# Optimization experiments

Measured on AMD Instinct MI355X. Metric: run time of the kernel, lower is better.

## Reference

```python
import jax, jax.numpy as jnp
from jax import lax
import numpy as np

D_MODEL = 1024
BATCH = 2
SEQ = 8192
DEPTH = 1
DEC_BATCH = 128
DEC_SEQ = 8
PAST_LEN = 2048
PAGE_SIZE = 128

D_MIX = D_MODEL
HG_HEADS = 8
HG_DK = 64
HG_DV = 64
HG_QK = HG_HEADS * HG_DK
HG_WIDTH = HG_HEADS * HG_DV
HG_CHUNK = 64
SB_HEADS = 8
SB_DH = 64
SB_WIDTH = SB_HEADS * SB_DH
SB_QBLOCK = 128
SB_SCALE = SB_DH ** -0.5
SB_BIAS_INIT = -7.0
N_MEM = 256
CA_HEADS = 4
CA_DH = D_MODEL // CA_HEADS
D_FF = 2816
CONV_W = 3
RMS_EPS = 1e-6
D_IN = 2 * HG_QK + 2 * HG_WIDTH + 3 * SB_WIDTH


def rmsnorm(x, g):
    xf = x.astype(jnp.float32)
    y = xf * lax.rsqrt(jnp.mean(xf * xf, axis=-1, keepdims=True) + RMS_EPS)
    return (y * g.astype(jnp.float32)).astype(x.dtype)


def hgrn2_recurrence(q, logf, k, v, s0, chunk):
    n, t, h, dk = q.shape
    dv = v.shape[-1]
    nc = t // chunk

    def to_chunks(a):
        return a.reshape(n, nc, chunk, h, a.shape[-1]).transpose(1, 0, 2, 3, 4)

    causal = jnp.tril(jnp.ones((chunk, chunk), dtype=bool))[None, :, :, None, None]

    def step(s, inp):
        qc, lfc, kc, vc = inp
        b = jnp.cumsum(lfc, axis=1)
        o_inter = jnp.einsum('nthk,nhkv->nthv', qc * jnp.exp(b), s)
        diff = jnp.where(causal, b[:, :, None] - b[:, None, :], 0.0)
        decay = jnp.where(causal, jnp.exp(diff), 0.0)
        att = jnp.einsum('nthk,ntshk,nshk->nhts', qc, decay, kc)
        o_intra = jnp.einsum('nhts,nshv->nthv', att, vc)
        b_last = b[:, -1]
        s_new = jnp.exp(b_last)[..., None] * s + jnp.einsum(
            'nshk,nshv->nhkv', kc * jnp.exp(b_last[:, None] - b), vc)
        return s_new, o_inter + o_intra

    s_t, o = lax.scan(step, s0, (to_chunks(q), to_chunks(logf), to_chunks(k), to_chunks(v)))
    return o.transpose(1, 0, 2, 3, 4).reshape(n, t, h, dv), s_t


def sb_attend(q, k, v, bias, q_pos, k_pos):
    z = jnp.einsum('nqhd,nkhd->nhqk', q.astype(jnp.float32), k.astype(jnp.float32)) * SB_SCALE
    z = z + bias.astype(jnp.float32)[None, :, None, None]
    strict = (k_pos[None, :] < q_pos[:, None])[None, None]
    c = jnp.where(strict, jax.nn.log_sigmoid(-z), 0.0)
    later = lax.cumsum(c, axis=3, reverse=True) - c
    a = jnp.where(strict, jnp.exp(jax.nn.log_sigmoid(z) + later), 0.0)
    return jnp.einsum('nhqk,nkhd->nqhd', a, v.astype(jnp.float32))


def stick_breaking(q, k, v, bias, q_offset):
    n, t, h, d = q.shape
    qb = min(SB_QBLOCK, t)
    nb = t // qb
    k_pos = jnp.arange(k.shape[1])

    def one_block(i):
        q_blk = lax.dynamic_slice_in_dim(q, i * qb, qb, axis=1)
        q_pos = q_offset + i * qb + jnp.arange(qb)
        return sb_attend(q_blk, k, v, bias, q_pos, k_pos)

    o = lax.map(one_block, jnp.arange(nb))
    return o.transpose(1, 0, 2, 3, 4).reshape(n, t, h, d)


def token_mix(h, p, lb, s0, past_k, past_v, chunk):
    n, t, _ = h.shape
    f32 = jnp.float32
    proj = h @ p['w_in']
    sizes = [HG_QK, HG_QK, HG_WIDTH, HG_WIDTH, SB_WIDTH, SB_WIDTH, SB_WIDTH]
    cuts = [int(c) for c in np.cumsum(sizes)[:-1]]
    hq, hf, hi, hgate, sq, sk, sv = jnp.split(proj, cuts, axis=-1)
    q = hq.reshape(n, t, HG_HEADS, HG_DK).astype(f32)
    f = lb + (1.0 - lb) * jax.nn.sigmoid(hf.reshape(n, t, HG_HEADS, HG_DK).astype(f32))
    vin = hi.reshape(n, t, HG_HEADS, HG_DV).astype(f32)
    o_hg, s_t = hgrn2_recurrence(q, jnp.log(f), 1.0 - f, vin, s0.astype(f32), chunk)
    o_hg = o_hg * lax.rsqrt(jnp.mean(o_hg * o_hg, axis=-1, keepdims=True) + RMS_EPS)
    o_hg = o_hg.reshape(n, t, HG_WIDTH) * p['hg_norm'].astype(f32) * jax.nn.silu(hgate.astype(f32))
    qs = sq.reshape(n, t, SB_HEADS, SB_DH)
    ks = sk.reshape(n, t, SB_HEADS, SB_DH)
    vs = sv.reshape(n, t, SB_HEADS, SB_DH)
    if past_k is None:
        keys, vals, offset = ks, vs, 0
    else:
        keys = jnp.concatenate([past_k.astype(ks.dtype), ks], axis=1)
        vals = jnp.concatenate([past_v.astype(vs.dtype), vs], axis=1)
        offset = past_k.shape[1]
    o_sb = stick_breaking(qs, keys, vals, p['sb_bias'], offset).reshape(n, t, SB_WIDTH)
    mixed = jnp.concatenate([o_hg, o_sb], axis=-1).astype(h.dtype) @ p['w_o']
    return mixed, s_t, ks, vs


def cross_attend(h, mk, mv, p):
    n, t, _ = h.shape
    q = (h @ p['w_cq']).reshape(n, t, CA_HEADS, CA_DH)
    s = jnp.einsum('nthd,nmhd->nhtm', q.astype(jnp.float32), mk.astype(jnp.float32)) * (CA_DH ** -0.5)
    pr = jax.nn.softmax(s, axis=-1)
    o = jnp.einsum('nhtm,nmhd->nthd', pr, mv.astype(jnp.float32))
    return o.reshape(n, t, CA_HEADS * CA_DH).astype(h.dtype) @ p['w_co']


def conv_ffn(h, p, buf):
    t = h.shape[1]
    u = h @ p['w_up']
    ext = jnp.concatenate([buf.astype(u.dtype), u], axis=1)
    c = p['conv_b'] + sum(p['conv_w'][j] * ext[:, j:j + t] for j in range(CONV_W))
    gate, val = jnp.split(c, 2, axis=-1)
    y = (jax.nn.gelu(gate, approximate=True) * val) @ p['w_down']
    return y, ext[:, t:]


def layer_forward(x, p, lb, s0, past_k, past_v, buf, mk, mv, chunk):
    mixed, s_t, k_new, v_new = token_mix(rmsnorm(x, p['g_mix_pre']), p, lb, s0, past_k, past_v, chunk)
    x = x + rmsnorm(mixed, p['g_mix_post'])
    x = x + rmsnorm(cross_attend(rmsnorm(x, p['g_ca_pre']), mk, mv, p), p['g_ca_post'])
    y, buf_new = conv_ffn(rmsnorm(x, p['g_ffn_pre']), p, buf)
    x = x + rmsnorm(y, p['g_ffn_post'])
    return x, s_t, k_new, v_new, buf_new


def memory_kv(mem, g, w_ck, w_cv):
    n = mem.shape[0]
    mn = rmsnorm(mem, g)
    mk = (mn @ w_ck).reshape(n, N_MEM, CA_HEADS, CA_DH)
    mv = (mn @ w_cv).reshape(n, N_MEM, CA_HEADS, CA_DH)
    return mk, mv


def setup_inputs(seed: int = 0) -> dict:
    key = jax.random.key(seed)
    ks = jax.random.split(key, 32)
    f32 = jnp.float32

    def nrm(k, shape, scale):
        return jax.random.normal(k, shape, f32) * scale

    def gain(k, shape):
        return 1.0 + 0.1 * jax.random.normal(k, shape, f32)

    n_pages = PAST_LEN // PAGE_SIZE
    n_pool = (DEC_BATCH * n_pages * 5) // 4
    perm = jax.random.permutation(ks[0], n_pool)
    page_table = perm[:DEC_BATCH * n_pages].reshape(DEC_BATCH, n_pages).astype(jnp.int32)
    return {
        'x_prompt': nrm(ks[1], (BATCH, SEQ, D_MODEL), 1.0),
        'x_sample': nrm(ks[2], (DEC_BATCH, DEC_SEQ, D_MODEL), 1.0),
        'cache_sb_k': nrm(ks[3], (DEPTH, n_pool, PAGE_SIZE, SB_HEADS, SB_DH), 1.0),
        'cache_sb_v': nrm(ks[4], (DEPTH, n_pool, PAGE_SIZE, SB_HEADS, SB_DH), 1.0),
        'state_hgrn': nrm(ks[5], (DEPTH, DEC_BATCH, HG_HEADS, HG_DK, HG_DV), 0.5),
        'state_ffn_conv': nrm(ks[6], (DEPTH, DEC_BATCH, CONV_W - 1, 2 * D_FF), 1.0),
        'cache_mem_k': nrm(ks[7], (DEPTH, DEC_BATCH, N_MEM, CA_HEADS, CA_DH), 1.0),
        'cache_mem_v': nrm(ks[8], (DEPTH, DEC_BATCH, N_MEM, CA_HEADS, CA_DH), 1.0),
        'page_table': page_table,
        'mem_prompt': nrm(ks[9], (BATCH, N_MEM, D_MODEL), 1.0),
        'w_in': nrm(ks[10], (DEPTH, D_MODEL, D_IN), D_MODEL ** -0.5),
        'hg_norm': gain(ks[11], (DEPTH, HG_WIDTH)),
        'hg_lb': nrm(ks[12], (DEPTH + 1, HG_QK), 0.5),
        'sb_bias': SB_BIAS_INIT + nrm(ks[29], (DEPTH, SB_HEADS), 0.5),
        'w_o': nrm(ks[13], (DEPTH, D_MIX, D_MODEL), D_MIX ** -0.5),
        'g_mix_pre': gain(ks[14], (DEPTH, D_MODEL)),
        'g_mix_post': gain(ks[15], (DEPTH, D_MODEL)),
        'g_ca_pre': gain(ks[16], (DEPTH, D_MODEL)),
        'g_ca_post': gain(ks[17], (DEPTH, D_MODEL)),
        'g_mem': gain(ks[18], (DEPTH, D_MODEL)),
        'w_cq': nrm(ks[19], (DEPTH, D_MODEL, D_MODEL), D_MODEL ** -0.5),
        'w_ck': nrm(ks[20], (DEPTH, D_MODEL, D_MODEL), D_MODEL ** -0.5),
        'w_cv': nrm(ks[21], (DEPTH, D_MODEL, D_MODEL), D_MODEL ** -0.5),
        'w_co': nrm(ks[22], (DEPTH, D_MODEL, D_MODEL), D_MODEL ** -0.5),
        'g_ffn_pre': gain(ks[23], (DEPTH, D_MODEL)),
        'g_ffn_post': gain(ks[24], (DEPTH, D_MODEL)),
        'w_up': nrm(ks[25], (DEPTH, D_MODEL, 2 * D_FF), D_MODEL ** -0.5),
        'conv_w': nrm(ks[26], (DEPTH, CONV_W, 2 * D_FF), CONV_W ** -0.5),
        'conv_b': nrm(ks[27], (DEPTH, 2 * D_FF), 0.01),
        'w_down': nrm(ks[28], (DEPTH, D_FF, D_MODEL), D_FF ** -0.5),
    }


def reference(x_prompt, x_sample, cache_sb_k, cache_sb_v, state_hgrn, state_ffn_conv,
              cache_mem_k, cache_mem_v, page_table, mem_prompt,
              w_in, hg_norm, hg_lb, sb_bias, w_o, g_mix_pre, g_mix_post, g_ca_pre, g_ca_post, g_mem,
              w_cq, w_ck, w_cv, w_co, g_ffn_pre, g_ffn_post, w_up, conv_w, conv_b, w_down):
    n_prompt, seq_len, _ = x_prompt.shape
    n_dec, dec_len, _ = x_sample.shape
    n_pages = page_table.shape[1]
    past_len = n_pages * PAGE_SIZE
    lower_bounds = jnp.cumsum(jax.nn.softmax(hg_lb.astype(jnp.float32), axis=0), axis=0)

    yp, ys = x_prompt, x_sample
    kp_l, vp_l, sp_l, bp_l, mkp_l, mvp_l = [], [], [], [], [], []
    ks_l, vs_l, ss_l, bs_l = [], [], [], []
    for l in range(DEPTH):
        p = {'w_in': w_in[l], 'hg_norm': hg_norm[l], 'sb_bias': sb_bias[l], 'w_o': w_o[l],
             'g_mix_pre': g_mix_pre[l], 'g_mix_post': g_mix_post[l],
             'g_ca_pre': g_ca_pre[l], 'g_ca_post': g_ca_post[l],
             'w_cq': w_cq[l], 'w_co': w_co[l],
             'g_ffn_pre': g_ffn_pre[l], 'g_ffn_post': g_ffn_post[l],
             'w_up': w_up[l], 'conv_w': conv_w[l], 'conv_b': conv_b[l], 'w_down': w_down[l]}
        lb = lower_bounds[l].reshape(HG_HEADS, HG_DK)

        mk_p, mv_p = memory_kv(mem_prompt, g_mem[l], w_ck[l], w_cv[l])
        s0_p = jnp.zeros((n_prompt, HG_HEADS, HG_DK, HG_DV), jnp.float32)
        buf_p = jnp.zeros((n_prompt, CONV_W - 1, 2 * D_FF), x_prompt.dtype)
        yp, s_p, k_p, v_p, nb_p = layer_forward(yp, p, lb, s0_p, None, None, buf_p,
                                                mk_p, mv_p, min(HG_CHUNK, seq_len))

        past_k = cache_sb_k[l][page_table].reshape(n_dec, past_len, SB_HEADS, SB_DH)
        past_v = cache_sb_v[l][page_table].reshape(n_dec, past_len, SB_HEADS, SB_DH)
        ys, s_s, k_s, v_s, nb_s = layer_forward(ys, p, lb, state_hgrn[l], past_k, past_v,
                                                state_ffn_conv[l], cache_mem_k[l], cache_mem_v[l],
                                                dec_len)

        kp_l.append(k_p); vp_l.append(v_p); sp_l.append(s_p); bp_l.append(nb_p)
        mkp_l.append(mk_p); mvp_l.append(mv_p)
        ks_l.append(k_s); vs_l.append(v_s); ss_l.append(s_s); bs_l.append(nb_s)

    return (yp, ys,
            jnp.stack(kp_l), jnp.stack(vp_l), jnp.stack(sp_l), jnp.stack(bp_l),
            jnp.stack(mkp_l), jnp.stack(mvp_l),
            jnp.stack(ks_l), jnp.stack(vs_l), jnp.stack(ss_l), jnp.stack(bs_l))
```

## Files before the change

kernel.hip:

```cpp
#include <hip/hip_runtime.h>
#include <cstdio>
#include <cstdint>
namespace pg8 {
#define PG8_LAS __attribute__((address_space(3)))
typedef unsigned short bf16_t;
typedef short bf16x8 __attribute__((ext_vector_type(8)));
typedef float f32x4 __attribute__((ext_vector_type(4)));
typedef unsigned u32x4 __attribute__((ext_vector_type(4)));
constexpr int BM = 256, BK = 64, HALF = 128, HTB = HALF * BK * 2  , STAGE_BYTES = 8 * HTB, NXCD = 8, WGM = 8;

__host__ __device__ __forceinline__ int lds_byte(int r, int c) { const int st = (r >> 4) * 2 + (c >> 5), rr = r & 15, cc = c & 31, ob = rr * 64 + cc * 2; return st * 1024 + (ob ^ (((ob >> 9) & 1) << 5)); }
__host__ __device__ __forceinline__ void stage_rc(int b, int& R, int& C) { const int st = b / 1024, sb = b % 1024, swz = sb ^ (((sb >> 9) & 1) << 5); R = (st >> 1) * 16 + swz / 64; C = (st & 1) * 32 + (swz % 64) / 2; }
__host__ __device__ __forceinline__ int perm32(int rho) { const int n = rho >> 4, i = rho & 15; return 8 * (i >> 2) + 4 * n + (i & 3); }

struct Unit { int pm, pn; };
struct Gemm { const bf16_t* A; const bf16_t* Bt; int M, N, K; };

struct StaticOrder {
    int nM, nN, nwg, G, c;
    __host__ __device__ void init(int M, int N, int G_, int c_) { nM = M / BM; nN = N / BM; nwg = nM * nN; G = G_; c = c_; }
    __host__ __device__ bool next(int i, Unit& u) const {
        const long L = (long)i * G + c; if (L >= nwg) return false;
        int wgid = (int)L; { const int q = nwg / NXCD, r = nwg % NXCD, xcd = wgid % NXCD, off = wgid / NXCD; wgid = (xcd < r ? xcd * (q + 1) : r * (q + 1) + (xcd - r) * q) + off; }
        const int nig = WGM * nN, gid = wgid / nig, fm = gid * WGM, gsz = (nM - fm) < WGM ? (nM - fm) : WGM;
// ... 398 lines not shown
__device__ __forceinline__ bf16x8s cat8(s16x4 lo, s16x4 hi) { return (bf16x8s){lo[0], lo[1], lo[2], lo[3], hi[0], hi[1], hi[2], hi[3]}; }
__device__ __forceinline__ f32x4 mfma16(bf16x8s a, bf16x8s b, f32x4 c) { return __builtin_amdgcn_mfma_f32_16x16x32_bf16(a, b, c, 0, 0, 0); }
__device__ __forceinline__ void hg_stage_v(const bf16* VH, int r0, int h, LAS bf16* Vt, int lane) {
#pragma unroll
    for (int it = 0; it < 8; ++it) { const int row = it * 8 + (lane >> 3), ch = lane & 7; const v4u w = *(const v4u*)(VH + (size_t)(r0 + row) * HW + h * HD + ch * 8); *(LAS v4u*)(Vt + row * HRS + ch * 8) = w; }
}
__device__ __forceinline__ void hgrn_h1(const Ctx& C, int cid) {
    const float* LF = (const float*)(C.ws + WS_LF); const bf16* VH = (const bf16*)(C.ws + WS_VH);
    float* UCT = (float*)(C.ws + WS_UCT); float* DC = (float*)(C.ws + WS_DC);
    const int lane = C.lane, i = lane & 15, g = lane >> 4;
    const int chain = cid >> 7, ci = cid & 127, b = chain >> 3, h = chain & 7, r0 = b * SEQ + ci * 64;
    LAS bf16* Vt = (LAS bf16*)(C.lds + RING_OFF + C.wave * 18432); LAS bf16* Kt = Vt + 64 * HRS;
    hg_stage_v(VH, r0, h, Vt, lane);
    const float* lfp = LF + (size_t)r0 * HW + h * HD + lane;
    float bl = 0.f;
#pragma unroll 16
    for (int t = 0; t < 64; ++t) bl += lfp[(size_t)t * HW];
    { float run = 0.f;
#pragma unroll 16
      for (int s = 0; s < 64; ++s) { const float lf = lfp[(size_t)s * HW]; run += lf; Kt[s * HRS + lane] = f2bf((1.f - __expf(lf)) * __expf(bl - run)); } }
    DC[(size_t)cid * 64 + lane] = __expf(bl);
    LDS_WAIT();
#pragma unroll
    for (int kb = 0; kb < 4; ++kb) {
        bf16x8s af[2];
#pragma unroll
        for (int ks = 0; ks < 2; ++ks) af[ks] = cat8(tr4(Kt + (32 * ks + 8 * g + (i >> 2)) * HRS + 16 * kb + (i & 3) * 4), tr4(Kt + (32 * ks + 8 * g + 4 + (i >> 2)) * HRS + 16 * kb + (i & 3) * 4));
#pragma unroll
        for (int db = 0; db < 4; ++db) {
            f32x4 acc = {0.f, 0.f, 0.f, 0.f};
#pragma unroll
            for (int ks = 0; ks < 2; ++ks) { const bf16x8s bfr = cat8(tr4(Vt + (32 * ks + 8 * g + (i >> 2)) * HRS + 16 * db + (i & 3) * 4), tr4(Vt + (32 * ks + 8 * g + 4 + (i >> 2)) * HRS + 16 * db + (i & 3) * 4));
                acc = mfma16(af[ks], bfr, acc); }
            *(f32x4*)(UCT + ((size_t)cid * 64 + 16 * db + i) * 64 + 16 * kb + 4 * g) = acc;
        }
    }
    LDS_WAIT();
}
__device__ __forceinline__ void hgrn_h2(const Ctx& C) {
    const float* UCT = (const float*)(C.ws + WS_UCT); const float* DC = (const float*)(C.ws + WS_DC); bf16* SCT = (bf16*)(C.ws + WS_SCT);
    const int lane = C.lane;
    for (int w = C.gw; w < NBATCH * NH * 64; w += C.ngw) {
        const int chain = w >> 6, d = w & 63; float S = 0.f;
        for (int c0 = 0; c0 < 128; c0 += 16) {
            float u[16], dc[16];
#pragma unroll
            for (int j = 0; j < 16; ++j) { const size_t cid = (size_t)chain * 128 + c0 + j; u[j] = UCT[(cid * 64 + d) * 64 + lane]; dc[j] = DC[cid * 64 + lane]; }
#pragma unroll
            for (int j = 0; j < 16; ++j) { const size_t cid = (size_t)chain * 128 + c0 + j; SCT[(cid * 64 + d) * 64 + lane] = f2bf(S); S = dc[j] * S + u[j]; }
        }
        C.out[O_HP + (size_t)chain * 4096 + lane * 64 + d] = S;
    }
}
__device__ __forceinline__ void hgrn_h3(const Ctx& C, int cid) {
    const float* LF = (const float*)(C.ws + WS_LF); const bf16* QH = (const bf16*)(C.ws + WS_QH); const bf16* VH = (const bf16*)(C.ws + WS_VH); const bf16* GH = (const bf16*)(C.ws + WS_GH);
    const bf16* SCT = (const bf16*)(C.ws + WS_SCT); bf16* OMIX = (bf16*)(C.ws + WS_OMIX); const float* hgn = (const float*)C.in[I_HGN];
    const int lane = C.lane, i = lane & 15, g = lane >> 4;
    const int chain = cid >> 7, ci = cid & 127, b = chain >> 3, h = chain & 7, r0 = b * SEQ + ci * 64;
    LAS bf16* Vt = (LAS bf16*)(C.lds + RING_OFF + C.wave * 18432); LAS bf16* Kb = Vt + 64 * HRS; LAS bf16* Qh = Kb + 16 * HRS; LAS bf16* Qt = Qh + 16 * HRS;
    hg_stage_v(VH, r0, h, Vt, lane);
    const float* lfp = LF + (size_t)r0 * HW + h * HD + lane; const bf16* qp = QH + (size_t)r0 * HW + h * HD + lane;
    float eb[4];
    bf16x8s sfr[4][2];
#pragma unroll
    for (int db = 0; db < 4; ++db)
#pragma unroll
        for (int ks = 0; ks < 2; ++ks) sfr[db][ks] = *(const bf16x8s*)(SCT + ((size_t)cid * 64 + 16 * db + i) * 64 + 32 * ks + 8 * g);
#pragma unroll
    for (int is = 0; is < 4; ++is) {
        const float ri = is ? eb[is - 1] : 0.f, er = __expf(ri);
        { float run = 0.f;
#pragma unroll
          for (int tt = 0; tt < 16; ++tt) { const int t = 16 * is + tt; run += lfp[(size_t)t * HW]; const float qt = bf2f(qp[(size_t)t * HW]) * __expf(run);
              Qt[tt * HRS + lane] = f2bf(qt); Qh[tt * HRS + lane] = f2bf(qt * er); }
          eb[is] = ri + run; }
        LDS_WAIT();
        bf16x8s qhf[2], qtf[2];
#pragma unroll
        for (int ks = 0; ks < 2; ++ks) { qhf[ks] = *(const LAS bf16x8s*)(Qh + i * HRS + 32 * ks + 8 * g); qtf[ks] = *(const LAS bf16x8s*)(Qt + i * HRS + 32 * ks + 8 * g); }
        f32x4 o[4];
#pragma unroll
        for (int db = 0; db < 4; ++db) { o[db] = (f32x4){0.f, 0.f, 0.f, 0.f};
#pragma unroll
            for (int ks = 0; ks < 2; ++ks) o[db] = mfma16(sfr[db][ks], qhf[ks], o[db]); }
#pragma unroll
        for (int jp = 0; jp <= is / 2; ++jp) {
            f32x4 x[2];
#pragma unroll
            for (int jj = 0; jj < 2; ++jj) {
                const int j = 2 * jp + jj; x[jj] = (f32x4){0.f, 0.f, 0.f, 0.f};
                if (j <= is) {
                    { float run = (j ? eb[j - 1] : 0.f) - ri;
#pragma unroll
                      for (int ss = 0; ss < 16; ++ss) { const int s = 16 * j + ss; const float lf = lfp[(size_t)s * HW]; run += lf; Kb[ss * HRS + lane] = f2bf((1.f - __expf(lf)) * __expf(-run)); } }
                    LDS_WAIT();
#pragma unroll
                    for (int ks = 0; ks < 2; ++ks) { const bf16x8s kf = *(const LAS bf16x8s*)(Kb + i * HRS + 32 * ks + 8 * g); x[jj] = mfma16(kf, qtf[ks], x[jj]); }
                    if (j == is) {
#pragma unroll
                        for (int e = 0; e < 4; ++e) if (4 * g + e > i) x[jj][e] = 0.f;
                    }
                    LDS_WAIT();
                }
            }
            bf16x8s pb; { const unsigned w0 = pk_bf16(x[0][0], x[0][1]), w1 = pk_bf16(x[0][2], x[0][3]), w2 = pk_bf16(x[1][0], x[1][1]), w3 = pk_bf16(x[1][2], x[1][3]); const v4u ww = {w0, w1, w2, w3}; pb = __builtin_bit_cast(bf16x8s, ww); }
            const int j0 = 2 * jp, j1 = (2 * jp + 1 <= is) ? 2 * jp + 1 : 2 * jp;
#pragma unroll
            for (int db = 0; db < 4; ++db) { const bf16x8s vf = cat8(tr4(Vt + (16 * j0 + 4 * g + (i >> 2)) * HRS + 16 * db + (i & 3) * 4), tr4(Vt + (16 * j1 + 4 * g + (i >> 2)) * HRS + 16 * db + (i & 3) * 4));
                o[db] = mfma16(vf, pb, o[db]); }
        }
        float ss = 0.f;
#pragma unroll
        for (int db = 0; db < 4; ++db) ss += (o[db][0] * o[db][0] + o[db][1] * o[db][1]) + (o[db][2] * o[db][2] + o[db][3] * o[db][3]);
        ss += __shfl_xor(ss, 16); ss += __shfl_xor(ss, 32);
        const float r = rsqrtf(ss * (1.f / HD) + RMS_EPS); const size_t row = (size_t)(r0 + 16 * is + i);
#pragma unroll
        for (int db = 0; db < 4; ++db) { const int d0 = h * HD + 16 * db + 4 * g; const v2u gw = *(const v2u*)(GH + row * HW + d0); const f32x4 gn = *(const f32x4*)(hgn + d0);
            const float g0 = bflo(gw.x), g1 = bfhi(gw.x), g2 = bflo(gw.y), g3 = bfhi(gw.y);
            v2u w; w.x = pk_bf16(o[db][0] * r * gn.x * (g0 / (1.f + __expf(-g0))), o[db][1] * r * gn.y * (g1 / (1.f + __expf(-g1))));
            w.y = pk_bf16(o[db][2] * r * gn.z * (g2 / (1.f + __expf(-g2))), o[db][3] * r * gn.w * (g3 / (1.f + __expf(-g3))));
            *(v2u*)(OMIX + row * DM + d0) = w; }
    }
    LDS_WAIT();
}
typedef float f32x16 __attribute__((ext_vector_type(16)));
constexpr int SB_RS = 72;
constexpr int SB_TILE = 64 * SB_RS;
__device__ __forceinline__ f32x16 mfma32(bf16x8s a, bf16x8s b, f32x16 c) { return __builtin_amdgcn_mfma_f32_32x32x16_bf16(a, b, c, 0, 0, 0); }
__device__ __forceinline__ int sb_crow(int r, int hi) { return (r & 3) + 8 * (r >> 2) + 4 * hi; }
__device__ __forceinline__ void sb_subtile(const LAS bf16* Kp, const LAS bf16* Vp, const bf16x8s (&qf)[4], float bias2, bool diag, int key0, int qpos, int hi, float& Cc, f32x16& o0, f32x16& o1) {
    f32x16 p;
#pragma unroll
    for (int r = 0; r < 16; ++r) p[r] = bias2;
#pragma unroll
    for (int ks = 0; ks < 4; ++ks) { const bf16x8s kf = *(const LAS bf16x8s*)(Kp + 16 * ks); p = mfma32(kf, qf[ks], p); }
    float E = 1.f;
#pragma unroll
    for (int r = 0; r < 16; ++r) { float u = __builtin_amdgcn_exp2f(p[r]); if (diag) u = (key0 + r < qpos) ? u : 0.f; const float tt = E * u; E += tt; p[r] = tt; }
    const float Ti = __builtin_amdgcn_rcpf(E), Tp = __shfl_xor(Ti, 32);
    const float G = Ti * (hi ? Cc : Cc * Tp);
    Cc = Cc * Ti * Tp;
#pragma unroll
    for (int r = 0; r < 16; ++r) p[r] *= G;
    bf16x8s pa[2];
#pragma unroll
    for (int s = 0; s < 2; ++s) { const v4u ww = {pk_bf16(p[8 * s], p[8 * s + 1]), pk_bf16(p[8 * s + 2], p[8 * s + 3]), pk_bf16(p[8 * s + 4], p[8 * s + 5]), pk_bf16(p[8 * s + 6], p[8 * s + 7])}; pa[s] = __builtin_bit_cast(bf16x8s, ww); }
#pragma unroll
    for (int s = 0; s < 2; ++s) {
        const LAS bf16* vb = Vp + 8 * s * SB_RS;
        const bf16x8s v0 = cat8(tr4(vb), tr4(vb + 4 * SB_RS)), v1 = cat8(tr4(vb + 32), tr4(vb + 4 * SB_RS + 32));
        o0 = mfma32(pa[s], v0, o0); o1 = mfma32(pa[s], v1, o1);
    }
}
__device__ __forceinline__ void sb_unit(const Ctx& C, int b, int h, int qb) {
    const bf16* SQ = (const bf16*)(C.ws + WS_SQ); const bf16* SK = (const bf16*)(C.ws + WS_SK); const bf16* SV = (const bf16*)(C.ws + WS_SV); bf16* OMIX = (bf16*)(C.ws + WS_OMIX);
    const int tid = C.tid, lane = C.lane, r32 = lane & 31, hi = lane >> 5, w = C.wave;
    const int q0 = qb * 256, qlo = q0 + 32 * w, qpos = qlo + r32;
    LAS bf16* Kl = (LAS bf16*)(C.lds + RING_OFF); LAS bf16* Vl = Kl + 2 * SB_TILE;
    const float bias2 = ((const float*)C.in[I_SBB])[h] * LOG2E;
    bf16x8s qf[4];
#pragma unroll
    for (int ks = 0; ks < 4; ++ks) qf[ks] = *(const bf16x8s*)(SQ + (size_t)(b * SEQ + qpos) * HW + h * HD + 16 * ks + 8 * hi);
    const int srow = tid >> 3, sch = tid & 7;
    const bf16* gk = SK + (size_t)(b * SEQ + srow) * HW + h * HD + sch * 8; const bf16* gv = SV + (size_t)(b * SEQ + srow) * HW + h * HD + sch * 8;
    const int soff = srow * SB_RS + sch * 8;
    const int nt = (q0 + 256) / 64;
    v4u rk = *(const v4u*)(gk + (size_t)(nt - 1) * 64 * HW), rv = *(const v4u*)(gv + (size_t)(nt - 1) * 64 * HW);
    *(LAS v4u*)(Kl + soff) = rk; *(LAS v4u*)(Vl + soff) = rv;
    __syncthreads();
    f32x16 o0, o1;
#pragma unroll
    for (int r = 0; r < 16; ++r) { o0[r] = 0.f; o1[r] = 0.f; }
    float Cc = 1.f;
    const int kap = 16 * ((r32 >> 2) & 1) + (r32 & 3) + 4 * (r32 >> 3);
    const int koff = kap * SB_RS + 8 * hi;
    const int gi = lane >> 4, i16 = lane & 15;
    const int voff = (16 * hi + (i16 >> 2)) * SB_RS + 16 * (gi & 1) + (i16 & 3) * 4;
    int cur = 0;
    for (int t = nt - 1; t >= 0; --t) {
        if (t > 0) { rk = *(const v4u*)(gk + (size_t)(t - 1) * 64 * HW); rv = *(const v4u*)(gv + (size_t)(t - 1) * 64 * HW); }
        const LAS bf16* Kc = Kl + cur * SB_TILE; const LAS bf16* Vc = Vl + cur * SB_TILE;
        if (64 * t <= qlo + 30) {
            const bool diag = 64 * t + 63 >= qlo;
#pragma unroll
            for (int sub = 1; sub >= 0; --sub) {
                if (diag && 64 * t + 32 * sub > qlo + 30) continue;
                sb_subtile(Kc + sub * 32 * SB_RS + koff, Vc + sub * 32 * SB_RS + voff, qf, bias2, diag, 64 * t + 32 * sub + 16 * hi, qpos, hi, Cc, o0, o1);
            }
        }
        if (t > 0) { *(LAS v4u*)(Kl + (cur ^ 1) * SB_TILE + soff) = rk; *(LAS v4u*)(Vl + (cur ^ 1) * SB_TILE + soff) = rv; }
        __syncthreads();
        cur ^= 1;
    }
    bf16* orow = OMIX + (size_t)(b * SEQ + qlo) * DM + HW + h * HD + r32;
#pragma unroll
    for (int r = 0; r < 16; ++r) { const int q = sb_crow(r, hi); orow[(size_t)q * DM] = f2bf(o0[r]); orow[(size_t)q * DM + 32] = f2bf(o1[r]); }
}
__device__ __forceinline__ void sb_prompt_phase(const Ctx& C) {
    const int G = gridDim.x, bid = blockIdx.x;
    const int vcu = (G % 8 == 0) ? (bid % 8) * (G / 8) + bid / 8 : bid;
    for (int p = vcu; p < NBATCH * NH * 16; p += G) {
        const int bh = p >> 4, s = p & 15;
        sb_unit(C, bh >> 3, bh & 7, 31 - s);
        sb_unit(C, bh >> 3, bh & 7, s);
    }
}

__device__ __forceinline__ void sbs_item(const Ctx& C, int n, int half) {
    const bf16* SQ = (const bf16*)(C.ws + WS_SQ); const bf16* SK = (const bf16*)(C.ws + WS_SK); const bf16* SV = (const bf16*)(C.ws + WS_SV);
    const float* ck = (const float*)C.in[I_CK]; const float* cv = (const float*)C.in[I_CV]; const int* pt = (const int*)C.in[I_PT];
    float* PO = (float*)(C.ws + WS_SBP); float* PC = PO + (size_t)NDEC * 2 * NH * TDEC * HD;
    const int lane = C.lane, r32 = lane & 31, hi = lane >> 5, h = C.wave;
    LAS bf16* Kt = (LAS bf16*)(C.lds + RING_OFF + C.wave * 9216); LAS bf16* Vt = Kt + 32 * SB_RS;
    const float bias2 = ((const float*)C.in[I_SBB])[h] * LOG2E;
    const int qpos = PAST + r32;
    bf16x8s qf[4];
#pragma unroll
    for (int ks = 0; ks < 4; ++ks) { qf[ks] = (bf16x8s){0, 0, 0, 0, 0, 0, 0, 0}; if (r32 < TDEC) qf[ks] = *(const bf16x8s*)(SQ + (size_t)(MP + n * TDEC + r32) * HW + h * HD + 16 * ks + 8 * hi); }
    f32x16 o0, o1;
#pragma unroll
    for (int r = 0; r < 16; ++r) { o0[r] = 0.f; o1[r] = 0.f; }
    float Cc = 1.f;
    const int kap = 16 * ((r32 >> 2) & 1) + (r32 & 3) + 4 * (r32 >> 3);
    const LAS bf16* Kp = Kt + kap * SB_RS + 8 * hi;
    const int gi = lane >> 4, i16 = lane & 15;
    const LAS bf16* Vp = Vt + (16 * hi + (i16 >> 2)) * SB_RS + 16 * (gi & 1) + (i16 & 3) * 4;
    const int srow = lane >> 4, sch = lane & 15;
    if (half == 1) {
#pragma unroll
        for (int it = 0; it < 8; ++it) { const int row = it * 4 + srow; v2u kw = {0u, 0u}, vw = {0u, 0u};
            if (row < TDEC) { kw = *(const v2u*)(SK + (size_t)(MP + n * TDEC + row) * HW + h * HD + sch * 4); vw = *(const v2u*)(SV + (size_t)(MP + n * TDEC + row) * HW + h * HD + sch * 4); }
            *(LAS v2u*)(Kt + row * SB_RS + sch * 4) = kw; *(LAS v2u*)(Vt + row * SB_RS + sch * 4) = vw; }
        LDS_WAIT();
        sb_subtile(Kp, Vp, qf, bias2, true, PAST + 16 * hi, qpos, hi, Cc, o0, o1);
        LDS_WAIT();
    }
    const int pg_hi = half ? NPAGES - 1 : NPAGES / 2 - 1, nsteps = (NPAGES / 2) * 4;
    f32x4 rk[8], rv[8];
    { const size_t base = (((size_t)pt[n * NPAGES + pg_hi] * PAGE + 96 + srow) * NH + h) * HD + sch * 4;
#pragma unroll
      for (int it = 0; it < 8; ++it) { rk[it] = *(const f32x4*)(ck + base + (size_t)it * 4 * NH * HD); rv[it] = *(const f32x4*)(cv + base + (size_t)it * 4 * NH * HD); } }
    for (int st = 0; st < nsteps; ++st) {
#pragma unroll
        for (int it = 0; it < 8; ++it) { const int row = it * 4 + srow;
            const v2u kw = {pk_bf16(rk[it].x, rk[it].y), pk_bf16(rk[it].z, rk[it].w)}, vw = {pk_bf16(rv[it].x, rv[it].y), pk_bf16(rv[it].z, rv[it].w)};
            *(LAS v2u*)(Kt + row * SB_RS + sch * 4) = kw; *(LAS v2u*)(Vt + row * SB_RS + sch * 4) = vw; }
        if (st + 1 < nsteps) { const int s2 = st + 1, pg = pg_hi - (s2 >> 2), sub = 3 - (s2 & 3);
            const size_t base = (((size_t)pt[n * NPAGES + pg] * PAGE + 32 * sub + srow) * NH + h) * HD + sch * 4;
#pragma unroll
            for (int it = 0; it < 8; ++it) { rk[it] = *(const f32x4*)(ck + base + (size_t)it * 4 * NH * HD); rv[it] = *(const f32x4*)(cv + base + (size_t)it * 4 * NH * HD); } }
        LDS_WAIT();
        sb_subtile(Kp, Vp, qf, bias2, false, 0, qpos, hi, Cc, o0, o1);
        LDS_WAIT();
    }
    float* po = PO + ((size_t)(n * 2 + half) * NH + h) * TDEC * HD;
#pragma unroll
    for (int r = 0; r < 4; ++r) { po[(r + 4 * hi) * HD + r32] = o0[r]; po[(r + 4 * hi) * HD + 32 + r32] = o1[r]; }
    if (lane < TDEC) PC[((size_t)(n * 2 + half) * NH + h) * TDEC + lane] = Cc;
}
__device__ __forceinline__ void sbs_phase(const Ctx& C) {
    for (int it = blockIdx.x; it < NDEC * 2; it += gridDim.x) sbs_item(C, it >> 1, it & 1);
}
__device__ __forceinline__ void sbs_combine(const Ctx& C) {
    const float* PO = (const float*)(C.ws + WS_SBP); const float* PC = PO + (size_t)NDEC * 2 * NH * TDEC * HD; bf16* OMIX = (bf16*)(C.ws + WS_OMIX);
    const int gt = C.gw * 64 + C.lane, ngt = C.ngw * 64;
    for (int e = gt; e < NDEC * NH * TDEC * HD; e += ngt) {
        const int d = e & 63, q = (e >> 6) & 7, h = (e >> 9) & 7, n = e >> 12;
        const size_t i1 = ((size_t)(n * 2 + 1) * NH + h) * TDEC + q, i0 = ((size_t)(n * 2) * NH + h) * TDEC + q;
        OMIX[(size_t)(MP + n * TDEC + q) * DM + HW + h * HD + d] = f2bf(PO[i1 * HD + d] + PC[i1] * PO[i0 * HD + d]);
    }
}
constexpr int CA_KRS = 264, CA_VRS = 288;
constexpr int CA_KT = 64 * CA_KRS, CA_VT = 64 * CA_VRS;
__device__ __forceinline__ void ca_unit(const Ctx& C, int b, int hh, int qblk) {
    const bf16* QCA = (const bf16*)(C.ws + WS_QCA); const bf16* MK = (const bf16*)(C.ws + WS_MK); const bf16* MV = (const bf16*)(C.ws + WS_MV); bf16* OCA = (bf16*)(C.ws + WS_OMIX);
    const int tid = C.tid, lane = C.lane, r32 = lane & 31, hi = lane >> 5, w = C.wave, gi = lane >> 4, i16 = lane & 15;
    LAS bf16* Kl = (LAS bf16*)(C.lds + RING_OFF); LAS bf16* Vl = Kl + 2 * CA_KT; LAS float* wsf = (LAS float*)(Vl + 2 * CA_VT) + w * 32;
    const size_t qrow = (size_t)b * SEQ + 256 * qblk + 32 * w;
    bf16x8s qf[16];
#pragma unroll
    for (int ks = 0; ks < 16; ++ks) qf[ks] = *(const bf16x8s*)(QCA + (qrow + r32) * DM + hh * CAD + 16 * ks + 8 * hi);
    const bf16* gk = MK + (size_t)(b * NMEM) * DM + hh * CAD; const bf16* gv = MV + (size_t)(b * NMEM) * DM + hh * CAD;
    v4u rg[4];
#define CA_LOAD(i) do { const bf16* src_ = ((i) < 4 ? gk : gv) + (size_t)(((i) & 3) * 64) * DM; _Pragma("unroll") for (int p_ = 0; p_ < 4; ++p_) { const int id_ = tid + 512 * p_; rg[p_] = *(const v4u*)(src_ + (size_t)(id_ >> 5) * DM + (id_ & 31) * 8); } } while (0)
#define CA_WRITE(i) do { _Pragma("unroll") for (int p_ = 0; p_ < 4; ++p_) { const int id_ = tid + 512 * p_; if ((i) < 4) *(LAS v4u*)(Kl + ((i) & 1) * CA_KT + (id_ >> 5) * CA_KRS + (id_ & 31) * 8) = rg[p_]; else *(LAS v4u*)(Vl + ((i) & 1) * CA_VT + (id_ >> 5) * CA_VRS + (id_ & 31) * 8) = rg[p_]; } } while (0)
    CA_LOAD(0); CA_WRITE(0); __syncthreads();
    f32x16 s[8];
#pragma unroll
    for (int j = 0; j < 8; ++j)
#pragma unroll
        for (int r = 0; r < 16; ++r) s[j][r] = 0.f;
#pragma unroll
    for (int kt = 0; kt < 4; ++kt) {
        if (kt < 3) CA_LOAD(kt + 1);
        const LAS bf16* Kc = Kl + (kt & 1) * CA_KT + r32 * CA_KRS + 8 * hi;
#pragma unroll
        for (int sub = 0; sub < 2; ++sub)
#pragma unroll
            for (int ks = 0; ks < 16; ++ks) { const bf16x8s kf = *(const LAS bf16x8s*)(Kc + sub * 32 * CA_KRS + 16 * ks); s[2 * kt + sub] = mfma32(kf, qf[ks], s[2 * kt + sub]); }
        if (kt < 3) { CA_WRITE(kt + 1); } __syncthreads();
    }
    float mx = s[0][0];
#pragma unroll
    for (int j = 0; j < 8; ++j)
#pragma unroll
        for (int r = 0; r < 16; ++r) mx = fmaxf(mx, s[j][r]);
    mx = fmaxf(mx, __shfl_xor(mx, 32));
    float l = 0.f;
#pragma unroll
    for (int j = 0; j < 8; ++j)
#pragma unroll
        for (int r = 0; r < 16; ++r) { s[j][r] = __builtin_amdgcn_exp2f(s[j][r] - mx); l += s[j][r]; }
    l += __shfl_xor(l, 32);
    if (hi == 0) wsf[r32] = l;
    bf16x8s pa[8][2];
#pragma unroll
    for (int j = 0; j < 8; ++j)
#pragma unroll
        for (int s2 = 0; s2 < 2; ++s2) { const v4u ww = {pk_bf16(s[j][8 * s2], s[j][8 * s2 + 1]), pk_bf16(s[j][8 * s2 + 2], s[j][8 * s2 + 3]), pk_bf16(s[j][8 * s2 + 4], s[j][8 * s2 + 5]), pk_bf16(s[j][8 * s2 + 6], s[j][8 * s2 + 7])}; pa[j][s2] = __builtin_bit_cast(bf16x8s, ww); }
    CA_LOAD(4); CA_WRITE(4); __syncthreads();
    f32x16 o[8];
#pragma unroll
    for (int j = 0; j < 8; ++j)
#pragma unroll
        for (int r = 0; r < 16; ++r) o[j][r] = 0.f;
#pragma unroll
    for (int kt = 0; kt < 4; ++kt) {
        if (kt >= 1 && kt < 3) CA_LOAD(kt + 5);
        const LAS bf16* Vc = Vl + (kt & 1) * CA_VT + (4 * hi + (i16 >> 2)) * CA_VRS + 16 * (gi & 1) + (i16 & 3) * 4;
#pragma unroll
        for (int sub = 0; sub < 2; ++sub)
#pragma unroll
            for (int s2 = 0; s2 < 2; ++s2)
#pragma unroll
                for (int dt = 0; dt < 8; ++dt) { const LAS bf16* vb = Vc + (32 * sub + 16 * s2) * CA_VRS + 32 * dt; const bf16x8s vf = cat8(tr4(vb), tr4(vb + 8 * CA_VRS)); o[dt] = mfma32(pa[2 * kt + sub][s2], vf, o[dt]); }
        if (kt == 0) CA_LOAD(5);
        if (kt < 3) { CA_WRITE(kt + 5); }
        __syncthreads();
    }
#undef CA_LOAD
#undef CA_WRITE
    float rl[16];
#pragma unroll
    for (int r = 0; r < 16; ++r) rl[r] = 1.f / wsf[sb_crow(r, hi)];
    bf16* orow = OCA + qrow * DM + hh * CAD + r32;
#pragma unroll
// ... 337 lines not shown
```

Baseline: 1.611 ms.

## Use 128-key tiles with software-pipelined QK/PV in stick-breaking prompt attention

The stick-breaking prompt attention loop now stages 128-key K/V tiles per iteration instead of 64, which halves the number of barriers. K and V get separate padded LDS row strides. Inside a tile the QK MFMA for the next 32-key subtile is issued before the weights and PV of the current one, so MFMA work overlaps the exp/cumulative-product math. The bias is folded into the MFMA accumulator init, and the cross-half exchange uses permlane32_swap instead of a shuffle. LDS footprint and register pressure increase, which may hurt occupancy.

```diff
diff --git a/kernel.hip b/kernel.hip
--- a/kernel.hip
+++ b/kernel.hip
@@ -574,46 +574,90 @@
         o0 = mfma32(pa[s], v0, o0); o1 = mfma32(pa[s], v1, o1);
     }
 }
+constexpr int SBK_RS = 72, SBV_RS = 160;
+constexpr int SBK_T = 128 * SBK_RS, SBV_T = 128 * SBV_RS;
+template <bool MASK>
+__device__ __forceinline__ void sb_weights(f32x16& p, int key0, int qpos, int hi, float& Cc, bf16x8s (&pa)[2]) {
+    float E = 1.f;
+#pragma unroll
+    for (int r = 0; r < 16; ++r) { float u = __builtin_amdgcn_exp2f(p[r]); if (MASK) u = (key0 + r < qpos) ? u : 0.f; const float tt = E * u; E += tt; p[r] = tt; }
+    const float Ti = __builtin_amdgcn_rcpf(E);
+    const auto rr = __builtin_amdgcn_permlane32_swap(__float_as_uint(Ti), __float_as_uint(Ti), false, false);
+    const float Tp = __uint_as_float(rr[0] == __float_as_uint(Ti) ? rr[1] : rr[0]);
+    const float G = Ti * (hi ? Cc : Cc * Tp);
+    Cc = Cc * Ti * Tp;
+#pragma unroll
+    for (int s = 0; s < 2; ++s) { const v4u ww = {pk_bf16(p[8 * s] * G, p[8 * s + 1] * G), pk_bf16(p[8 * s + 2] * G, p[8 * s + 3] * G), pk_bf16(p[8 * s + 4] * G, p[8 * s + 5] * G), pk_bf16(p[8 * s + 6] * G, p[8 * s + 7] * G)}; pa[s] = __builtin_bit_cast(bf16x8s, ww); }
+}
 __device__ __forceinline__ void sb_unit(const Ctx& C, int b, int h, int qb) {
     const bf16* SQ = (const bf16*)(C.ws + WS_SQ); const bf16* SK = (const bf16*)(C.ws + WS_SK); const bf16* SV = (const bf16*)(C.ws + WS_SV); bf16* OMIX = (bf16*)(C.ws + WS_OMIX);
     const int tid = C.tid, lane = C.lane, r32 = lane & 31, hi = lane >> 5, w = C.wave;
     const int q0 = qb * 256, qlo = q0 + 32 * w, qpos = qlo + r32;
-    LAS bf16* Kl = (LAS bf16*)(C.lds + RING_OFF); LAS bf16* Vl = Kl + 2 * SB_TILE;
+    LAS bf16* Kl = (LAS bf16*)(C.lds + RING_OFF); LAS bf16* Vl = Kl + 2 * SBK_T;
     const float bias2 = ((const float*)C.in[I_SBB])[h] * LOG2E;
     bf16x8s qf[4];
 #pragma unroll
     for (int ks = 0; ks < 4; ++ks) qf[ks] = *(const bf16x8s*)(SQ + (size_t)(b * SEQ + qpos) * HW + h * HD + 16 * ks + 8 * hi);
     const int srow = tid >> 3, sch = tid & 7;
     const bf16* gk = SK + (size_t)(b * SEQ + srow) * HW + h * HD + sch * 8; const bf16* gv = SV + (size_t)(b * SEQ + srow) * HW + h * HD + sch * 8;
-    const int soff = srow * SB_RS + sch * 8;
-    const int nt = (q0 + 256) / 64;
-    v4u rk = *(const v4u*)(gk + (size_t)(nt - 1) * 64 * HW), rv = *(const v4u*)(gv + (size_t)(nt - 1) * 64 * HW);
-    *(LAS v4u*)(Kl + soff) = rk; *(LAS v4u*)(Vl + soff) = rv;
+    const int skoff = srow * SBK_RS + sch * 8, svoff = srow * SBV_RS + sch * 8;
+    const int nt = (q0 + 256) / 128, sd = q0 / 32 + w;
+    v4u rk[2], rv[2];
+#pragma unroll
+    for (int j = 0; j < 2; ++j) { rk[j] = *(const v4u*)(gk + (size_t)((nt - 1) * 128 + 64 * j) * HW); rv[j] = *(const v4u*)(gv + (size_t)((nt - 1) * 128 + 64 * j) * HW); }
+#pragma unroll
+    for (int j = 0; j < 2; ++j) { *(LAS v4u*)(Kl + skoff + 64 * j * SBK_RS) = rk[j]; *(LAS v4u*)(Vl + svoff + 64 * j * SBV_RS) = rv[j]; }
+    asm volatile("" :: "v"(qf[0]), "v"(qf[1]), "v"(qf[2]), "v"(qf[3]));
     __syncthreads();
     f32x16 o0, o1;
 #pragma unroll
     for (int r = 0; r < 16; ++r) { o0[r] = 0.f; o1[r] = 0.f; }
     float Cc = 1.f;
     const int kap = 16 * ((r32 >> 2) & 1) + (r32 & 3) + 4 * (r32 >> 3);
-    const int koff = kap * SB_RS + 8 * hi;
+    const int koff = kap * SBK_RS + 8 * hi;
     const int gi = lane >> 4, i16 = lane & 15;
-    const int voff = (16 * hi + (i16 >> 2)) * SB_RS + 16 * (gi & 1) + (i16 & 3) * 4;
+    const int voff = (16 * hi + (i16 >> 2)) * SBV_RS + 16 * (gi & 1) + (i16 & 3) * 4;
+    f32x16 pinit;
+#pragma unroll
+    for (int r = 0; r < 16; ++r) pinit[r] = bias2;
+#define SB_QK(dst, sub) do { const LAS bf16* kp_ = Kc + (sub) * 32 * SBK_RS + koff; bf16x8s kf_[4]; _Pragma("unroll") for (int ks = 0; ks < 4; ++ks) kf_[ks] = *(const LAS bf16x8s*)(kp_ + 16 * ks); \
+        dst = mfma32(kf_[0], qf[0], pinit); dst = mfma32(kf_[1], qf[1], dst); dst = mfma32(kf_[2], qf[2], dst); dst = mfma32(kf_[3], qf[3], dst); } while (0)
+#define SB_PV(sub) do { const LAS bf16* vb_ = Vc + (sub) * 32 * SBV_RS + voff; \
+        const bf16x8s v00 = cat8(tr4(vb_), tr4(vb_ + 4 * SBV_RS)), v01 = cat8(tr4(vb_ + 32), tr4(vb_ + 4 * SBV_RS + 32)); \
+        const bf16x8s v10 = cat8(tr4(vb_ + 8 * SBV_RS), tr4(vb_ + 12 * SBV_RS)), v11 = cat8(tr4(vb_ + 8 * SBV_RS + 32), tr4(vb_ + 12 * SBV_RS + 32)); \
+        o0 = mfma32(pa[0], v00, o0); o1 = mfma32(pa[0], v01, o1); o0 = mfma32(pa[1], v10, o0); o1 = mfma32(pa[1], v11, o1); } while (0)
     int cur = 0;
-    for (int t = nt - 1; t >= 0; --t) {
-        if (t > 0) { rk = *(const v4u*)(gk + (size_t)(t - 1) * 64 * HW); rv = *(const v4u*)(gv + (size_t)(t - 1) * 64 * HW); }
-        const LAS bf16* Kc = Kl + cur * SB_TILE; const LAS bf16* Vc = Vl + cur * SB_TILE;
-        if (64 * t <= qlo + 30) {
-            const bool diag = 64 * t + 63 >= qlo;
-#pragma unroll
-            for (int sub = 1; sub >= 0; --sub) {
-                if (diag && 64 * t + 32 * sub > qlo + 30) continue;
-                sb_subtile(Kc + sub * 32 * SB_RS + koff, Vc + sub * 32 * SB_RS + voff, qf, bias2, diag, 64 * t + 32 * sub + 16 * hi, qpos, hi, Cc, o0, o1);
+    for (int T = nt - 1; T >= 0; --T) {
+        if (T > 0) {
+#pragma unroll
+            for (int j = 0; j < 2; ++j) { rk[j] = *(const v4u*)(gk + (size_t)((T - 1) * 128 + 64 * j) * HW); rv[j] = *(const v4u*)(gv + (size_t)((T - 1) * 128 + 64 * j) * HW); }
+        }
+        const LAS bf16* Kc = Kl + cur * SBK_T; const LAS bf16* Vc = Vl + cur * SBV_T;
+        const int top = sd - 4 * T;
+        if (top >= 0) {
+            const int hs = top < 3 ? top : 3;
+            f32x16 pc, pn; bf16x8s pa[2];
+            if (hs == 3) SB_QK(pc, 3); else if (hs == 2) SB_QK(pc, 2); else if (hs == 1) SB_QK(pc, 1); else SB_QK(pc, 0);
+#pragma unroll
+            for (int sub = 3; sub >= 0; --sub) {
+                if (sub <= hs) {
+                    if (sub > 0) SB_QK(pn, sub - 1);
+                    const int key0 = 128 * T + 32 * sub + 16 * hi;
+                    if (sub == top) sb_weights<true>(pc, key0, qpos, hi, Cc, pa); else sb_weights<false>(pc, key0, qpos, hi, Cc, pa);
+                    SB_PV(sub);
+                    if (sub > 0) pc = pn;
+                }
             }
         }
-        if (t > 0) { *(LAS v4u*)(Kl + (cur ^ 1) * SB_TILE + soff) = rk; *(LAS v4u*)(Vl + (cur ^ 1) * SB_TILE + soff) = rv; }
+        if (T > 0) {
+#pragma unroll
+            for (int j = 0; j < 2; ++j) { *(LAS v4u*)(Kl + (cur ^ 1) * SBK_T + skoff + 64 * j * SBK_RS) = rk[j]; *(LAS v4u*)(Vl + (cur ^ 1) * SBV_T + svoff + 64 * j * SBV_RS) = rv[j]; }
+        }
         __syncthreads();
         cur ^= 1;
     }
+#undef SB_QK
+#undef SB_PV
     bf16* orow = OMIX + (size_t)(b * SEQ + qlo) * DM + HW + h * HD + r32;
 #pragma unroll
     for (int r = 0; r < 16; ++r) { const int q = sb_crow(r, hi); orow[(size_t)q * DM] = f2bf(o0[r]); orow[(size_t)q * DM + 32] = f2bf(o1[r]); }
```

New measurement: 1.530 ms. 1.05x faster.
